# Kernel optimization log

Measured on AMD Instinct MI355X. Metric: run time of the kernel, lower is better.

## Reference

```python
import math
import jax, jax.numpy as jnp
from jax import lax


D_MODEL = 1024
BATCH = 2
SEQ = 8192
DEPTH = 2
DEC_BATCH = 128
DEC_SEQ = 8
PAST_LEN = 8192

N_A_LAYERS = DEPTH // 2
N_B_LAYERS = DEPTH - N_A_LAYERS
GLA_HEADS = 4
GLA_DK = D_MODEL // 2 // GLA_HEADS
GLA_DV = D_MODEL // GLA_HEADS
GLA_RANK = 16
GLA_TAU = 16.0
GLA_CHUNK = 64
IN_A_COLS = 2 * GLA_HEADS * GLA_DK + 2 * GLA_HEADS * GLA_DV + GLA_RANK
SWA_HEADS = 16
SWA_KV_HEADS = 4
SWA_GROUP = SWA_HEADS // SWA_KV_HEADS
SWA_HEAD_DIM = 64
WINDOW = 128
REL_BUCKETS = 32
REL_MAX_DIST = 128
D_FF = 4 * D_MODEL
PLE_DIM = 256
EPS = 1e-6


def rmsnorm(x, gain):
    xf = x.astype(jnp.float32)
    xf = xf * lax.rsqrt(jnp.mean(xf * xf, axis=-1, keepdims=True) + EPS)
    return (xf * gain.astype(jnp.float32)).astype(x.dtype)


def rel_bucket(d):
    max_exact = REL_BUCKETS // 2
    df = jnp.maximum(d, 1).astype(jnp.float32)
    large = max_exact + (jnp.log(df / max_exact) / math.log(REL_MAX_DIST / max_exact)
                         * (REL_BUCKETS - max_exact)).astype(jnp.int32)
    large = jnp.minimum(large, REL_BUCKETS - 1)
    return jnp.where(d < max_exact, d, large)


def gla_recurrence(q, k, v, lg, s0):
    b, s = q.shape[:2]
    c = GLA_CHUNK if s % GLA_CHUNK == 0 else s
    nc = s // c

    def to_chunks(t):
        return t.reshape(b, nc, c, GLA_HEADS, t.shape[-1]).transpose(1, 0, 3, 2, 4)

    causal = jnp.tril(jnp.ones((c, c), bool))[:, :, None]

    def step(state, inp):
        qc, kc, vc, lc = [t.astype(jnp.float32) for t in inp]
        bc = jnp.cumsum(lc, axis=-2)
        diff = bc[:, :, :, None, :] - bc[:, :, None, :, :]
        decay = jnp.where(causal, jnp.exp(jnp.where(causal, diff, 0.0)), 0.0)
        attn = jnp.einsum('bhid,bhjd,bhijd->bhij', qc, kc, decay)
        o = jnp.einsum('bhij,bhje->bhie', attn, vc) + jnp.einsum('bhid,bhde->bhie', qc * jnp.exp(bc), state)
        last = bc[:, :, -1:, :]
        new_state = (jnp.exp(last[:, :, 0, :])[..., None] * state
                     + jnp.einsum('bhjd,bhje->bhde', kc * jnp.exp(last - bc), vc))
        return new_state, o

    s_fin, o = lax.scan(step, s0.astype(jnp.float32),
                        (to_chunks(q), to_chunks(k), to_chunks(v), to_chunks(lg)))
    o = o.transpose(1, 0, 3, 2, 4).reshape(b, s, GLA_HEADS, GLA_DV)
    return o, s_fin


def gla_mixer(hn, s0, w_in, w_a2, b_a2, o_gain, w_out):
    b, s, _ = hn.shape
    nq = GLA_HEADS * GLA_DK
    nv = GLA_HEADS * GLA_DV
    proj = hn @ w_in
    q, k, v, g, a = jnp.split(proj, [nq, 2 * nq, 2 * nq + nv, 2 * nq + 2 * nv], axis=-1)
    lg = jax.nn.log_sigmoid((a @ w_a2 + b_a2).astype(jnp.float32)) / GLA_TAU
    o, s_fin = gla_recurrence(q.reshape(b, s, GLA_HEADS, GLA_DK) * GLA_DK ** -0.5,
                              k.reshape(b, s, GLA_HEADS, GLA_DK),
                              v.reshape(b, s, GLA_HEADS, GLA_DV),
                              lg.reshape(b, s, GLA_HEADS, GLA_DK), s0)
    o = rmsnorm(o.astype(hn.dtype), o_gain).reshape(b, s, nv)
    return (o * jax.nn.silu(g)) @ w_out, s_fin.astype(hn.dtype)


def swa_core(q, k, v, qpos, kpos, rel_bias, sinks):
    n, nq = qpos.shape
    nk = kpos.shape[1]
    d = qpos[:, :, None] - kpos[:, None, :]
    valid = (d >= 0) & (d < WINDOW) & (kpos[:, None, :] >= 0)
    bias = rel_bias.astype(jnp.float32).T[:, rel_bucket(jnp.maximum(d, 0))]
    bias = bias.reshape(SWA_KV_HEADS, SWA_GROUP, n, nq, nk).transpose(2, 0, 1, 3, 4)
    logits = jnp.einsum('bnqhgd,bnshd->bnhgqs', q, k).astype(jnp.float32) * SWA_HEAD_DIM ** -0.5 + bias
    logits = jnp.where(valid[None, :, None, None], logits, -jnp.inf)
    sink = sinks.astype(jnp.float32).reshape(SWA_KV_HEADS, SWA_GROUP)[:, :, None, None]
    m = jnp.maximum(jnp.max(logits, axis=-1, keepdims=True), sink)
    e = jnp.exp(logits - m)
    p = e / (jnp.sum(e, axis=-1, keepdims=True) + jnp.exp(sink - m))
    return jnp.einsum('bnhgqs,bnshd->bnqhgd', p.astype(v.dtype), v)


def swa_mixer(hn, k_new, v_new, past_k, past_v, w_q, w_o, sinks, rel_bias):
    b, s, _ = hn.shape
    q = (hn @ w_q).reshape(b, s, SWA_KV_HEADS, SWA_GROUP, SWA_HEAD_DIM)
    if past_k is None:
        nb = s // WINDOW
        q = q.reshape(b, nb, WINDOW, SWA_KV_HEADS, SWA_GROUP, SWA_HEAD_DIM)

        def band(t):
            tb = jnp.concatenate([jnp.zeros_like(t[:, :WINDOW]), t], axis=1)
            tb = tb.reshape(b, nb + 1, WINDOW, SWA_KV_HEADS, SWA_HEAD_DIM)
            return jnp.concatenate([tb[:, :-1], tb[:, 1:]], axis=2)

        kb, vb = band(k_new), band(v_new)
        qpos = jnp.arange(s, dtype=jnp.int32).reshape(nb, WINDOW)
        kpos = ((jnp.arange(nb, dtype=jnp.int32)[:, None] - 1) * WINDOW
                + jnp.arange(2 * WINDOW, dtype=jnp.int32)[None, :])
    else:
        n_past = past_k.shape[1]
        kb = jnp.concatenate([past_k, k_new], axis=1)[:, None]
        vb = jnp.concatenate([past_v, v_new], axis=1)[:, None]
        q = q[:, None]
        qpos = (PAST_LEN + jnp.arange(s, dtype=jnp.int32))[None]
        kpos = (PAST_LEN - n_past + jnp.arange(n_past + s, dtype=jnp.int32))[None]
    o = swa_core(q, kb, vb, qpos, kpos, rel_bias, sinks)
    return o.reshape(b, s, SWA_HEADS * SWA_HEAD_DIM) @ w_o


def sq_relu_mlp(hn, w_up, w_down):
    return jnp.square(jax.nn.relu(hn @ w_up)) @ w_down


def trunk(x, p, gla_state, past_k, past_v, w):
    h = x
    b, s, _ = x.shape
    gla_states = []
    k_sh = v_sh = None
    for i in range(DEPTH):
        hn = rmsnorm(h, w['norm_mix'][i])
        if i < N_A_LAYERS:
            y, s_fin = gla_mixer(hn, gla_state[i], w['w_in_a'][i], w['w_a2'][i], w['b_a2'][i],
                                 w['gla_o_gain'][i], w['w_out_a'][i])
            gla_states.append(s_fin)
        else:
            j = i - N_A_LAYERS
            y = swa_mixer(hn, k_sh, v_sh, past_k, past_v, w['w_q_b'][j], w['w_o_b'][j],
                          w['sinks'][j], w['rel_bias'])
        h = h + y
        h = h + sq_relu_mlp(rmsnorm(h, w['norm_mlp'][i]), w['w_up'][i], w['w_down'][i])
        gate = jax.nn.sigmoid(rmsnorm(h, w['norm_ple'][i]) @ w['w_ple_gate'][i])
        h = h + gate * (p[i] @ w['w_ple'][i])
        if i == N_A_LAYERS - 1:
            kv = rmsnorm(h, w['norm_kv']) @ w['w_kv']
            k_sh, v_sh = jnp.split(kv, 2, axis=-1)
            k_sh = k_sh.reshape(b, s, SWA_KV_HEADS, SWA_HEAD_DIM)
            v_sh = v_sh.reshape(b, s, SWA_KV_HEADS, SWA_HEAD_DIM)
    y = rmsnorm(h, w['norm_final'])
    if past_k is None:
        keep = min(WINDOW, s)
        new_k, new_v = k_sh[:, s - keep:], v_sh[:, s - keep:]
    else:
        n_past = past_k.shape[1]
        new_k = jnp.concatenate([past_k, k_sh], axis=1)[:, -n_past:]
        new_v = jnp.concatenate([past_v, v_sh], axis=1)[:, -n_past:]
    return y, jnp.stack(gla_states), new_k, new_v


def setup_inputs(seed: int = 0) -> dict:
    key = jax.random.key(seed)
    ks = iter(jax.random.split(key, 32))

    def nrm(shape, scale):
        return jax.random.normal(next(ks), shape, jnp.float32) * scale

    def gain(shape):
        return 1.0 + nrm(shape, 0.02)

    n_win = min(WINDOW, PAST_LEN)
    return {
        'x_prompt': nrm((BATCH, SEQ, D_MODEL), 1.0),
        'x_sample': nrm((DEC_BATCH, DEC_SEQ, D_MODEL), 1.0),
        'state_gla': nrm((N_A_LAYERS, DEC_BATCH, GLA_HEADS, GLA_DK, GLA_DV), 0.5),
        'cache_win_k': nrm((DEC_BATCH, n_win, SWA_KV_HEADS, SWA_HEAD_DIM), 1.0),
        'cache_win_v': nrm((DEC_BATCH, n_win, SWA_KV_HEADS, SWA_HEAD_DIM), 1.0),
        'p_prompt': nrm((DEPTH, BATCH, SEQ, PLE_DIM), 1.0),
        'p_sample': nrm((DEPTH, DEC_BATCH, DEC_SEQ, PLE_DIM), 1.0),
        'norm_mix': gain((DEPTH, D_MODEL)),
        'norm_mlp': gain((DEPTH, D_MODEL)),
        'norm_ple': gain((DEPTH, D_MODEL)),
        'norm_kv': gain((D_MODEL,)),
        'norm_final': gain((D_MODEL,)),
        'w_in_a': nrm((N_A_LAYERS, D_MODEL, IN_A_COLS), D_MODEL ** -0.5),
        'w_a2': nrm((N_A_LAYERS, GLA_RANK, GLA_HEADS * GLA_DK), GLA_RANK ** -0.5),
        'b_a2': nrm((N_A_LAYERS, GLA_HEADS * GLA_DK), 0.1),
        'gla_o_gain': gain((N_A_LAYERS, GLA_DV)),
        'w_out_a': nrm((N_A_LAYERS, GLA_HEADS * GLA_DV, D_MODEL), (GLA_HEADS * GLA_DV) ** -0.5),
        'w_kv': nrm((D_MODEL, 2 * SWA_KV_HEADS * SWA_HEAD_DIM), D_MODEL ** -0.5),
        'w_q_b': nrm((N_B_LAYERS, D_MODEL, SWA_HEADS * SWA_HEAD_DIM), D_MODEL ** -0.5),
        'w_o_b': nrm((N_B_LAYERS, SWA_HEADS * SWA_HEAD_DIM, D_MODEL), (SWA_HEADS * SWA_HEAD_DIM) ** -0.5),
        'sinks': nrm((N_B_LAYERS, SWA_HEADS), 0.5),
        'rel_bias': nrm((REL_BUCKETS, SWA_HEADS), 0.5),
        'w_up': nrm((DEPTH, D_MODEL, D_FF), D_MODEL ** -0.5),
        'w_down': nrm((DEPTH, D_FF, D_MODEL), D_FF ** -0.5),
        'w_ple': nrm((DEPTH, PLE_DIM, D_MODEL), PLE_DIM ** -0.5),
        'w_ple_gate': nrm((DEPTH, D_MODEL, D_MODEL), D_MODEL ** -0.5),
    }


def reference(x_prompt, x_sample, state_gla, cache_win_k, cache_win_v, p_prompt, p_sample,
              norm_mix, norm_mlp, norm_ple, norm_kv, norm_final,
              w_in_a, w_a2, b_a2, gla_o_gain, w_out_a,
              w_kv, w_q_b, w_o_b, sinks, rel_bias,
              w_up, w_down, w_ple, w_ple_gate):
    w = dict(norm_mix=norm_mix, norm_mlp=norm_mlp, norm_ple=norm_ple, norm_kv=norm_kv,
             norm_final=norm_final, w_in_a=w_in_a, w_a2=w_a2, b_a2=b_a2, gla_o_gain=gla_o_gain,
             w_out_a=w_out_a, w_kv=w_kv, w_q_b=w_q_b, w_o_b=w_o_b, sinks=sinks, rel_bias=rel_bias,
             w_up=w_up, w_down=w_down, w_ple=w_ple, w_ple_gate=w_ple_gate)
    b = x_prompt.shape[0]
    gla0_prompt = jnp.zeros((N_A_LAYERS, b, GLA_HEADS, GLA_DK, GLA_DV), x_prompt.dtype)
    y_prompt, state_gla_prompt, cache_win_k_prompt, cache_win_v_prompt = trunk(
        x_prompt, p_prompt, gla0_prompt, None, None, w)
    y_sample, state_gla_sample, cache_win_k_sample, cache_win_v_sample = trunk(
        x_sample, p_sample, state_gla, cache_win_k, cache_win_v, w)
    return (y_prompt, y_sample, state_gla_prompt, state_gla_sample,
            cache_win_k_prompt, cache_win_v_prompt, cache_win_k_sample, cache_win_v_sample)
```

## Files before the change

kernel.hip:

```cpp
#include <hip/hip_runtime.h>
#include <hip/hip_cooperative_groups.h>
#include <cstdio>
#include <cstdint>
namespace cg = cooperative_groups;

#define LAS __attribute__((address_space(3)))
#define GAS __attribute__((address_space(1)))
typedef unsigned short bf16_t;
typedef short bf16x8 __attribute__((ext_vector_type(8)));
typedef short s16x4 __attribute__((ext_vector_type(4)));
typedef float f32x4 __attribute__((ext_vector_type(4)));
typedef float f32x2 __attribute__((ext_vector_type(2)));
typedef unsigned u32x4 __attribute__((ext_vector_type(4)));
typedef unsigned u32x2 __attribute__((ext_vector_type(2)));

#ifndef MK_SPLIT
#define MK_SPLIT 0
#endif

constexpr int DM = 1024, SEQ = 8192, NBATCH = 2, MP = NBATCH * SEQ, SB = 128, SS = 8, MS = SB * SS, M = MP + MS, NPAN = M / 256;
constexpr int NQK = 512, NV = 1024, N_IN = 3584, FF = 4096, PLE = 256, NKVQ = 1536, IN_A_COLS = 3088;
constexpr int NCHUNK = 128, NBH = 8, NCH_ALL = NBH * NCHUNK;
constexpr float EPS = 1e-6f, LOG2E = 1.4426950408889634f;
constexpr int HID_SPLIT = 51;
// ... 16 lines not shown
constexpr size_t WS_W_O = WS_W_KVQ + (size_t)NKVQ * DM * 2;
constexpr size_t WS_XB = WS_W_O + (size_t)DM * DM * 2;
constexpr size_t WS_PB = WS_XB + (size_t)M * DM * 2;
constexpr size_t WS_R1 = WS_PB + (size_t)M * PLE * 2;
constexpr size_t R1_BYTES = (size_t)HID_SPLIT * 256 * FF * 2;
constexpr size_t WS_Q1 = WS_R1, WS_K1 = WS_Q1 + (size_t)M * NQK * 2, WS_V1 = WS_K1 + (size_t)M * NQK * 2, WS_G1 = WS_V1 + (size_t)M * NV * 2;
static_assert(WS_G1 + (size_t)M * NV * 2 == WS_R1 + R1_BYTES, "R1 map");
constexpr size_t WS_R3 = WS_R1 + R1_BYTES;
static_assert((size_t)(NPAN - HID_SPLIT) * 256 * FF * 2 == (size_t)M * DM * 2, "R3 map");
constexpr size_t WS_KVR = WS_R3 + (size_t)M * DM * 2;
constexpr size_t WS_PLQ = WS_KVR + (size_t)M * NQK * 2;
constexpr size_t WS_SSQ = WS_PLQ + (size_t)M * DM * 2;
constexpr size_t WS_DV = WS_SSQ + (size_t)2 * M * 16 * 4;
constexpr size_t WS_END = WS_DV + (size_t)NCH_ALL * 128 * 4;

__device__ __forceinline__ float bf2f(unsigned short b) { return __uint_as_float((unsigned)b << 16); }
__device__ __forceinline__ float bflo(unsigned w) { return __uint_as_float(w << 16); }
__device__ __forceinline__ float bfhi(unsigned w) { return __uint_as_float(w & 0xffff0000u); }
typedef __bf16 bf16x2_t __attribute__((ext_vector_type(2)));
__device__ __forceinline__ unsigned pk2(float lo, float hi) { const f32x2 v = {lo, hi}; const bf16x2_t b = __builtin_convertvector(v, bf16x2_t); return __builtin_bit_cast(unsigned, b); }
__device__ __forceinline__ float fexp(float x) { return __builtin_amdgcn_exp2f(x * LOG2E); }
__device__ __forceinline__ float frcp(float x) { return __builtin_amdgcn_rcpf(x); }
__device__ __forceinline__ float frsq(float x) { return __builtin_amdgcn_rsqf(x); }
__device__ __forceinline__ float fsigmoid(float x) { return frcp(1.f + fexp(-x)); }
__device__ __forceinline__ float logsig(float x) { return fminf(x, 0.f) - __logf(1.f + fexp(-fabsf(x))); }
__device__ __forceinline__ s16x4 trd(const LAS bf16_t* p) { return __builtin_bit_cast(s16x4, __builtin_amdgcn_ds_read_tr16_b64_v4i16((LAS s16x4*)p)); }
__device__ __forceinline__ bf16x8 cat8(s16x4 lo, s16x4 hi) { return (bf16x8){lo[0], lo[1], lo[2], lo[3], hi[0], hi[1], hi[2], hi[3]}; }
__device__ __forceinline__ void st_wt(float* p, float v) { __hip_atomic_store(p, v, __ATOMIC_RELAXED, __HIP_MEMORY_SCOPE_AGENT); }
__device__ __forceinline__ float wave_sum(float v) {
#pragma unroll
    for (int o = 1; o < 64; o <<= 1) v += __shfl_xor(v, o);
    return v;
}
__device__ __forceinline__ float row_r(const float* ssq, int row) {
    const f32x4* p = (const f32x4*)(ssq + (size_t)row * 16);
    const f32x4 a = p[0], b = p[1], c = p[2], d = p[3];
    const f32x4 s = (a + b) + (c + d);
    return frsq(((s.x + s.y) + (s.z + s.w)) * (1.f / 1024.f) + EPS);
}

namespace pg8 {
constexpr int BM = 256, BK = 64, HALF = 128, HTB = HALF * BK * 2, STAGE_BYTES = 8 * HTB, NXCD = 8, WGM = 8;
__host__ __device__ __forceinline__ int lds_byte(int r, int c) { const int st = (r >> 4) * 2 + (c >> 5), rr = r & 15, cc = c & 31, ob = rr * 64 + cc * 2; return st * 1024 + (ob ^ (((ob >> 9) & 1) << 5)); }
__host__ __device__ __forceinline__ void stage_rc(int b, int& R, int& C) { const int st = b / 1024, sb = b % 1024, swz = sb ^ (((sb >> 9) & 1) << 5); R = (st >> 1) * 16 + swz / 64; C = (st & 1) * 32 + (swz % 64) / 2; }
__host__ __device__ __forceinline__ int perm32(int rho) { const int n = rho >> 4, i = rho & 15; return 8 * (i >> 2) + 4 * n + (i & 3); }
struct Unit { int pm, pn; };
struct Gemm { const bf16_t* A; const bf16_t* A2; int split; const bf16_t* Bt; int M, N, K; };
struct StaticOrder {
    int nM, nN, nwg, G, c;
    __device__ void init(int M_, int N, int G_, int c_) { nM = M_ / BM; nN = N / BM; nwg = nM * nN; G = G_; c = c_; }
    __device__ bool next(int i, Unit& u) const {
        const long L = (long)i * G + c; if (L >= nwg) return false;
        int wgid = (int)L; { const int q = nwg / NXCD, r = nwg % NXCD, xcd = wgid % NXCD, off = wgid / NXCD; wgid = (xcd < r ? xcd * (q + 1) : r * (q + 1) + (xcd - r) * q) + off; }
        const int nig = WGM * nN, gid = wgid / nig, fm = gid * WGM, gsz = (nM - fm) < WGM ? (nM - fm) : WGM;
        u.pm = fm + ((wgid % nig) % gsz); u.pn = (wgid % nig) / gsz; return true;
    }
};

template <class Epi>
__device__ __forceinline__ void gemm_phase(LAS unsigned char* lds, const Gemm g, const StaticOrder& S, const Epi& E) {
    const int tid = threadIdx.x, wid = __builtin_amdgcn_readfirstlane(tid >> 6), lane = tid & 63, wr = wid >> 2, wc = wid & 3, fr = lane & 15, fq = lane >> 4;
    const int K = g.K, nt = K / BK;
    unsigned voffA[2], voffB[2];
#pragma unroll
    for (int i = 0; i < 2; ++i) { int R, C; stage_rc(tid * 16 + i * 8192, R, C); const int Rb = (R & ~31) + perm32(R & 31);
        voffA[i] = (unsigned)(R * K + C) * 2u; voffB[i] = (unsigned)(Rb * K + C) * 2u; }
    const size_t kstep = (size_t)(BK * 2);
    const size_t hstep = (size_t)HALF * K * 2;
    const size_t tstep = 2 * hstep;
// ... 102 lines not shown
        EPI_ROWLOOP { const int lr = ai * HALF + wr * 64 + m * 16 + fr, row = u.pm * BM + lr; const float r = rtab[lr];
#pragma unroll
            for (int bj = 0; bj < 2; ++bj) { f32x4 v0 = acc[ai][bj][m][0] * r, v1 = acc[ai][bj][m][1] * r;
                if (is_lg) { v0 += bb[bj][0]; v1 += bb[bj][1];
#pragma unroll
                    for (int e = 0; e < 4; ++e) { v0[e] = logsig(v0[e]) * (1.f / 16.f); v1[e] = logsig(v1[e]) * (1.f / 16.f); } }
                *(u32x4*)(base + (size_t)row * ld + col + bj * HALF) = pack8(v0, v1); } }
    }
};
template <bool FROM_X> struct EpiRes {
    const float* X0; const float* X1; const bf16_t* BB; bf16_t* XO; float* ssq_out; float sc;
    __device__ __forceinline__ const float* rsrc() const { return nullptr; }
    __device__ __forceinline__ void operator()(const f32x4 (&acc)[2][2][4][2], const Unit& u, int wr, int wc, int fr, int fq, LAS float* rtab, int tid) const {
        const int col = u.pn * BM + wc * 32 + 8 * fq;
#pragma unroll
        for (int ai = 0; ai < 2; ++ai) {
            f32x4 b0[4][2], b1[4][2]; u32x4 bw[4][2];
#pragma unroll
            for (int m = 0; m < 4; ++m) { const int row = u.pm * BM + ai * HALF + wr * 64 + m * 16 + fr;
#pragma unroll
                for (int bj = 0; bj < 2; ++bj) {
                    if (FROM_X) { const float* src = (u.pm < MP / 256 ? X0 + (size_t)row * DM : X1 + (size_t)(row - MP) * DM) + col + bj * HALF; b0[m][bj] = *(const f32x4*)src; b1[m][bj] = *(const f32x4*)(src + 4); }
                    else bw[m][bj] = *(const u32x4*)(BB + (size_t)row * DM + col + bj * HALF); } }
            if (!FROM_X) asm volatile("" ::: "memory");
#pragma unroll
            for (int m = 0; m < 4; ++m) { const int row = u.pm * BM + ai * HALF + wr * 64 + m * 16 + fr; float s = 0.f;
#pragma unroll
                for (int bj = 0; bj < 2; ++bj) {
                    if (!FROM_X) { const u32x4 w = bw[m][bj]; b0[m][bj] = (f32x4){bflo(w.x), bfhi(w.x), bflo(w.y), bfhi(w.y)}; b1[m][bj] = (f32x4){bflo(w.z), bfhi(w.z), bflo(w.w), bfhi(w.w)}; }
                    const f32x4 v0 = acc[ai][bj][m][0] * sc + b0[m][bj], v1 = acc[ai][bj][m][1] * sc + b1[m][bj];
                    *(u32x4*)(XO + (size_t)row * DM + col + bj * HALF) = pack8(v0, v1);
                    s += (v0[0] * v0[0] + v0[1] * v0[1]) + (v0[2] * v0[2] + v0[3] * v0[3]) + (v1[0] * v1[0] + v1[1] * v1[1]) + (v1[2] * v1[2] + v1[3] * v1[3]); }
                s += __shfl_xor(s, 16); s += __shfl_xor(s, 32);
                if (fq == 0) st_wt(ssq_out + (size_t)row * 16 + u.pn * 4 + wc, s); }
        }
    }
};
struct EpiUp {
    bf16_t* HA; bf16_t* HB; const float* ssq;
    __device__ __forceinline__ const float* rsrc() const { return ssq; }
    __device__ __forceinline__ void operator()(const f32x4 (&acc)[2][2][4][2], const Unit& u, int wr, int wc, int fr, int fq, LAS float* rtab, int tid) const {
        bf16_t* base = u.pm < HID_SPLIT ? HA + (size_t)u.pm * 256 * FF : HB + (size_t)(u.pm - HID_SPLIT) * 256 * FF;
        const int col = u.pn * BM + wc * 32 + 8 * fq;
        EPI_ROWLOOP { const int lr = ai * HALF + wr * 64 + m * 16 + fr; const float r = rtab[lr];
#pragma unroll
            for (int bj = 0; bj < 2; ++bj) { f32x4 v0 = acc[ai][bj][m][0] * r, v1 = acc[ai][bj][m][1] * r;
#pragma unroll
                for (int e = 0; e < 4; ++e) { const float a = fmaxf(v0[e], 0.f), b = fmaxf(v1[e], 0.f); v0[e] = a * a; v1[e] = b * b; }
                *(u32x4*)(base + (size_t)lr * FF + col + bj * HALF) = pack8(v0, v1); } }
    }
};
struct EpiPl {
    bf16_t* PL;
    __device__ __forceinline__ const float* rsrc() const { return nullptr; }
    __device__ __forceinline__ void operator()(const f32x4 (&acc)[2][2][4][2], const Unit& u, int wr, int wc, int fr, int fq, LAS float* rtab, int tid) const {
        const int col = u.pn * BM + wc * 32 + 8 * fq;
        EPI_ROWLOOP { const int row = u.pm * BM + ai * HALF + wr * 64 + m * 16 + fr;
#pragma unroll
            for (int bj = 0; bj < 2; ++bj) *(u32x4*)(PL + (size_t)row * DM + col + bj * HALF) = pack8(acc[ai][bj][m][0], acc[ai][bj][m][1]); }
    }
};
template <bool LAST> struct EpiGate {
    float* HO; const bf16_t* BB; const bf16_t* PL; bf16_t* OB; const float* ssq_in; float* ssq_out; float sc;
    __device__ __forceinline__ const float* rsrc() const { return ssq_in; }
    __device__ __forceinline__ void operator()(const f32x4 (&acc)[2][2][4][2], const Unit& u, int wr, int wc, int fr, int fq, LAS float* rtab, int tid) const {
        const int col = u.pn * BM + wc * 32 + 8 * fq;
#pragma unroll
        for (int ai = 0; ai < 2; ++ai) {
            u32x4 bw[4][2], pw[4][2];
#pragma unroll
            for (int m = 0; m < 4; ++m) { const size_t off0 = (size_t)(u.pm * BM + ai * HALF + wr * 64 + m * 16 + fr) * DM + col;
#pragma unroll
                for (int bj = 0; bj < 2; ++bj) { bw[m][bj] = *(const u32x4*)(BB + off0 + bj * HALF); pw[m][bj] = *(const u32x4*)(PL + off0 + bj * HALF); } }
#pragma unroll
            for (int m = 0; m < 4; ++m) { const int lr = ai * HALF + wr * 64 + m * 16 + fr, row = u.pm * BM + lr; const float r = rtab[lr];
                float s = 0.f;
#pragma unroll
                for (int bj = 0; bj < 2; ++bj) { const size_t off = (size_t)row * DM + col + bj * HALF; const u32x4 b_ = bw[m][bj], p_ = pw[m][bj];
                    const f32x4 b0 = {bflo(b_.x), bfhi(b_.x), bflo(b_.y), bfhi(b_.y)}, b1 = {bflo(b_.z), bfhi(b_.z), bflo(b_.w), bfhi(b_.w)};
                    const f32x4 p0 = {bflo(p_.x), bfhi(p_.x), bflo(p_.y), bfhi(p_.y)}, p1 = {bflo(p_.z), bfhi(p_.z), bflo(p_.w), bfhi(p_.w)};
                    f32x4 v0 = acc[ai][bj][m][0] * r, v1 = acc[ai][bj][m][1] * r;
#pragma unroll
                    for (int e = 0; e < 4; ++e) { v0[e] = b0[e] + fsigmoid(v0[e]) * p0[e] * sc; v1[e] = b1[e] + fsigmoid(v1[e]) * p1[e] * sc; }
                    if (LAST) { *(f32x4*)(HO + off) = v0; *(f32x4*)(HO + off + 4) = v1; }
                    else { *(u32x4*)(OB + off) = pack8(v0, v1);
                        s += (v0[0] * v0[0] + v0[1] * v0[1]) + (v0[2] * v0[2] + v0[3] * v0[3]) + (v1[0] * v1[0] + v1[1] * v1[1]) + (v1[2] * v1[2] + v1[3] * v1[3]); } }
                if (!LAST) { s += __shfl_xor(s, 16); s += __shfl_xor(s, 32); if (fq == 0) st_wt(ssq_out + (size_t)row * 16 + u.pn * 4 + wc, s); } }
        }
    }
};
struct EpiKvq {
    bf16_t* KV; bf16_t* Qb; const float* ssq; float *CKP, *CVP, *CKS, *CVS;
    __device__ __forceinline__ const float* rsrc() const { return ssq; }
    __device__ __forceinline__ void operator()(const f32x4 (&acc)[2][2][4][2], const Unit& u, int wr, int wc, int fr, int fq, LAS float* rtab, int tid) const {
        const int pn = u.pn, c = wc * 32 + 8 * fq;
        EPI_ROWLOOP { const int lr = ai * HALF + wr * 64 + m * 16 + fr, row = u.pm * BM + lr; const float r = rtab[lr];
            float* cdst = nullptr;
            if (pn < 2) {
                if (row < MP) { const int b = row >> 13, t = row & (SEQ - 1); if (t >= SEQ - 128) cdst = (pn == 0 ? CKP : CVP) + ((size_t)(b * 128 + t - (SEQ - 128)) * 256 + c); }
                else { const int rs = row - MP, sb = rs >> 3, i = rs & 7; cdst = (pn == 0 ? CKS : CVS) + ((size_t)(sb * 128 + 120 + i) * 256 + c); }
            }
            bf16_t* dst = pn < 2 ? KV + (size_t)row * 512 + pn * 256 + c : Qb + (size_t)row * DM + (pn - 2) * 256 + c;
#pragma unroll
            for (int bj = 0; bj < 2; ++bj) { const f32x4 v0 = acc[ai][bj][m][0] * r, v1 = acc[ai][bj][m][1] * r;
                *(u32x4*)(dst + bj * HALF) = pack8(v0, v1);
                if (cdst) { *(f32x4*)(cdst + bj * HALF) = v0; *(f32x4*)(cdst + bj * HALF + 4) = v1; } } }
    }
};
}


namespace mg {
constexpr int KT = 256, LDT = KT + 8, TILE_B = 64 * LDT * 2;
template <class Epi>
__device__ __forceinline__ void mini_gemm(LAS unsigned char* lds, const bf16_t* A  , const bf16_t* Bt  , int N, int K, int G, int bx, const Epi& E) {
    const int tid = threadIdx.x, lane = tid & 63, wave = __builtin_amdgcn_readfirstlane(tid >> 6), l15 = lane & 15, g = lane >> 4;
    const int rt = wave & 3, chh = wave >> 2, nk = K / KT, units = 16 * (N / 64);
    LAS float* red = (LAS float*)(lds + 4 * TILE_B);
    for (int u = bx; u < units; u += G) {
        const int rm = u & 15, cn = u >> 4;
        const bf16_t* Ag = A + (size_t)(rm * 64) * K; const bf16_t* Bg = Bt + (size_t)(cn * 64) * K;
        u32x4 ra0[4], rb0[4], ra1[4], rb1[4];
#define MG_LOAD(ra, rb, kt) do { _Pragma("unroll") for (int i = 0; i < 4; ++i) { const int c = tid + 512 * i, row = c >> 5, ch = c & 31; \
            ra[i] = *(const u32x4*)(Ag + (size_t)row * K + (kt) * KT + ch * 8); rb[i] = *(const u32x4*)(Bg + (size_t)row * K + (kt) * KT + ch * 8); } } while (0)
#define MG_STORE(ra, rb, b) do { _Pragma("unroll") for (int i = 0; i < 4; ++i) { const int c = tid + 512 * i, row = c >> 5, ch = c & 31; \
            *(LAS u32x4*)(lds + (b) * 2 * TILE_B + (row * LDT + ch * 8) * 2) = ra[i]; *(LAS u32x4*)(lds + (b) * 2 * TILE_B + TILE_B + (row * LDT + ch * 8) * 2) = rb[i]; } } while (0)
#define MG_COMPUTE(b) do { const LAS bf16_t* Al = (const LAS bf16_t*)(lds + (b) * 2 * TILE_B); const LAS bf16_t* Bl = (const LAS bf16_t*)(lds + (b) * 2 * TILE_B + TILE_B); \
            _Pragma("unroll") for (int ks = 0; ks < KT / 32; ++ks) { const bf16x8 Af = *(const LAS bf16x8*)(Al + (16 * rt + l15) * LDT + 32 * ks + 8 * g); \
                _Pragma("unroll") for (int t = 0; t < 2; ++t) { const bf16x8 Bf = *(const LAS bf16x8*)(Bl + (16 * (2 * chh + t) + l15) * LDT + 32 * ks + 8 * g); \
                    acc[t] = __builtin_amdgcn_mfma_f32_16x16x32_bf16(Bf, Af, acc[t], 0, 0, 0); } } } while (0)
        f32x4 acc[2] = {(f32x4){0.f, 0.f, 0.f, 0.f}, (f32x4){0.f, 0.f, 0.f, 0.f}};
#define MG_BAR() do { asm volatile("s_waitcnt lgkmcnt(0)" ::: "memory"); __builtin_amdgcn_s_barrier(); asm volatile("" ::: "memory"); } while (0)
        MG_LOAD(ra0, rb0, 0); if (nk > 1) MG_LOAD(ra1, rb1, 1);
        MG_STORE(ra0, rb0, 0); MG_BAR();
        for (int kt = 0; kt < nk; kt += 2) {
            if (kt + 2 < nk) MG_LOAD(ra0, rb0, kt + 2);
            MG_COMPUTE(0);
            if (kt + 1 < nk) MG_STORE(ra1, rb1, 1);
            MG_BAR();
            if (kt + 1 < nk) {
                if (kt + 3 < nk) MG_LOAD(ra1, rb1, kt + 3);
                MG_COMPUTE(1);
                if (kt + 2 < nk) MG_STORE(ra0, rb0, 0);
                MG_BAR();
            }
        }
#undef MG_BAR
        const int row = MP + rm * 64 + 16 * rt + l15; float s = 0.f;
#pragma unroll
        for (int t = 0; t < 2; ++t) { const f32x4 o = E(row, cn * 64 + 16 * (2 * chh + t) + 4 * g, acc[t]); s += (o[0] * o[0] + o[1] * o[1]) + (o[2] * o[2] + o[3] * o[3]); }
        if (Epi::SSQ) { s += __shfl_xor(s, 16); s += __shfl_xor(s, 32); if (g == 0) red[(16 * rt + l15) * 2 + chh] = s;
            __syncthreads();
            if (tid < 64) st_wt(E.ssq_out + (size_t)(MP + rm * 64 + tid) * 16 + cn, red[tid * 2] + red[tid * 2 + 1]);
            __syncthreads(); }
#undef MG_LOAD
#undef MG_STORE
#undef MG_COMPUTE
    }
}
__device__ __forceinline__ u32x2 pack4(const f32x4 v) { u32x2 w; w.x = pk2(v[0], v[1]); w.y = pk2(v[2], v[3]); return w; }
template <bool FROM_X> struct MRes {
    static constexpr bool SSQ = true; const float* X1; const bf16_t* BB; bf16_t* XO; float* ssq_out; float sc;
    __device__ __forceinline__ f32x4 operator()(int row, int col, const f32x4 v) const {
        f32x4 b; if (FROM_X) b = *(const f32x4*)(X1 + (size_t)(row - MP) * DM + col); else { const u32x2 w = *(const u32x2*)(BB + (size_t)row * DM + col); b = (f32x4){bflo(w.x), bfhi(w.x), bflo(w.y), bfhi(w.y)}; }
        const f32x4 o = b + v * sc; *(u32x2*)(XO + (size_t)row * DM + col) = pack4(o); return o; }
};
struct MPl { static constexpr bool SSQ = false; bf16_t* PL; float* ssq_out;
    __device__ __forceinline__ f32x4 operator()(int row, int col, const f32x4 v) const { *(u32x2*)(PL + (size_t)row * DM + col) = pack4(v); return v; } };
struct MUp { static constexpr bool SSQ = false; bf16_t* HS  ; const float* ssq; float* ssq_out;
    __device__ __forceinline__ f32x4 operator()(int row, int col, const f32x4 v) const { const float r = row_r(ssq, row); f32x4 o;
#pragma unroll
        for (int e = 0; e < 4; ++e) { const float a = fmaxf(v[e] * r, 0.f); o[e] = a * a; }
        *(u32x2*)(HS + (size_t)(row - MP) * FF + col) = pack4(o); return o; } };
template <bool LAST> struct MGate { static constexpr bool SSQ = !LAST; float* HO; const bf16_t* BB; const bf16_t* PL; bf16_t* OB; const float* ssq_in; float* ssq_out; float sc;
    __device__ __forceinline__ f32x4 operator()(int row, int col, const f32x4 v) const { const float r = row_r(ssq_in, row); const size_t off = (size_t)row * DM + col;
        const u32x2 bw = *(const u32x2*)(BB + off), pw = *(const u32x2*)(PL + off);
        const f32x4 b = {bflo(bw.x), bfhi(bw.x), bflo(bw.y), bfhi(bw.y)}, p = {bflo(pw.x), bfhi(pw.x), bflo(pw.y), bfhi(pw.y)}; f32x4 o;
#pragma unroll
        for (int e = 0; e < 4; ++e) o[e] = b[e] + fsigmoid(v[e] * r) * p[e] * sc;
        if (LAST) *(f32x4*)(HO + off) = o; else *(u32x2*)(OB + off) = pack4(o); return o; } };
}

constexpr int NWAVES = 8, NTHREADS = 512;
constexpr int RING_BYTES = 131072, LDS_BYTES = 147456;
struct Args { const float* in[26]; float* out; unsigned char* ws; int ph_lo, ph_hi; };

// ... 17 lines not shown
        *(u32x4*)(J.dst + (size_t)(n0 + n) * J.kk + k0 + 8 * c) = o; }
    asm volatile("s_waitcnt lgkmcnt(0)" ::: "memory");
}

constexpr int T128 = 144, T256 = 272, TP = 80;
#define LDS_BAR() do { asm volatile("s_waitcnt lgkmcnt(0)" ::: "memory"); __builtin_amdgcn_s_barrier(); asm volatile("" ::: "memory"); } while (0)
struct GlaRegs { u32x4 lg[2], v[4], k[2], q[2]; };
template <bool WITH_Q, bool DO_LKQ = true, bool DO_V = true>
__device__ __forceinline__ void gla_fetch(GlaRegs& R, int item, const bf16_t* Q1, const bf16_t* K1, const bf16_t* V1, const bf16_t* LGp, int tid) {
    const int bh = item >> 7, c = item & 127, b = bh >> 2, h = bh & 3; const size_t row0 = (size_t)b * SEQ + c * 64;
    if (DO_LKQ) {
#pragma unroll
        for (int i = 0; i < 2; ++i) { const int x = tid + NTHREADS * i, j = x >> 4, d8 = (x & 15) * 8; const size_t off = (row0 + j) * NQK + h * 128 + d8;
            R.lg[i] = *(const u32x4*)(LGp + off); R.k[i] = *(const u32x4*)(K1 + off); if (WITH_Q) R.q[i] = *(const u32x4*)(Q1 + off); } }
    if (DO_V) {
#pragma unroll
        for (int i = 0; i < 4; ++i) { const int x = tid + NTHREADS * i, j = x >> 5, e8 = (x & 31) * 8; R.v[i] = *(const u32x4*)(V1 + (row0 + j) * NV + h * 256 + e8); } }
}
__device__ __forceinline__ void gla_stage_lg_v(const GlaRegs& R, LAS float* bc, LAS bf16_t* vt, int tid) {
#pragma unroll
    for (int i = 0; i < 2; ++i) { const int x = tid + NTHREADS * i, j = x >> 4, d8 = (x & 15) * 8; const u32x4 w = R.lg[i];
        *(LAS f32x4*)(bc + j * 128 + d8) = (f32x4){bflo(w.x), bfhi(w.x), bflo(w.y), bfhi(w.y)}; *(LAS f32x4*)(bc + j * 128 + d8 + 4) = (f32x4){bflo(w.z), bfhi(w.z), bflo(w.w), bfhi(w.w)}; }
#pragma unroll
    for (int i = 0; i < 4; ++i) { const int x = tid + NTHREADS * i, j = x >> 5, e8 = (x & 31) * 8; *(LAS u32x4*)(vt + j * T256 + e8) = R.v[i]; }
    LDS_BAR();
    if (tid < 128) { float s = 0.f;
#pragma unroll 8
        for (int j = 0; j < 64; ++j) { s += bc[j * 128 + tid]; bc[j * 128 + tid] = s; } }
    LDS_BAR();
}
constexpr int NSUP = 32, NSUP_ALL = NBH * NSUP;
template <bool OUT>
__device__ __forceinline__ void gla_super_phase(LAS unsigned char* lds, int G, int bx, const bf16_t* Q1, const bf16_t* K1, const bf16_t* V1, const bf16_t* G1, const bf16_t* LGp, bf16_t* US, float* DVS,
                                                const float* ogain, bf16_t* OG, int tid, int lane, int wave) {
    LAS float* bc = (LAS float*)lds;
    LAS bf16_t* Pm = (LAS bf16_t*)lds;
    LAS bf16_t* qt = (LAS bf16_t*)(lds + 32768);
    LAS bf16_t* kt = qt + 64 * T128;
    LAS bf16_t* kd = kt + 64 * T128;
    LAS bf16_t* vt = kd + 64 * T128;
    LAS float* red = (LAS float*)(lds + 32768 + 3 * 64 * T128 * 2 + 64 * T256 * 2);
    LAS float* em = red + 512;
    LAS float* dvl = em + 128;
    const int l15 = lane & 15, g = lane >> 4, q = l15 >> 2, p = l15 & 3;
    f32x4 gn[2] = {(f32x4){0.f, 0.f, 0.f, 0.f}, (f32x4){0.f, 0.f, 0.f, 0.f}};
    if (OUT) {
#pragma unroll
        for (int t = 0; t < 2; ++t) gn[t] = *(const f32x4*)(ogain + 16 * (2 * wave + t) + 4 * g); }
    GlaRegs R;
    if (bx < NSUP_ALL) gla_fetch<OUT>(R, (bx >> 5) * NCHUNK + (bx & 31) * 4, Q1, K1, V1, LGp, tid);
    for (int item = bx; item < NSUP_ALL; item += G) {
        const int bh = item >> 5, sc = item & 31, b = bh >> 2, h = bh & 3;
        f32x4 S[8][2];
        if (OUT) {
#pragma unroll
            for (int dt = 0; dt < 8; ++dt)
#pragma unroll
                for (int t = 0; t < 2; ++t) { const u32x2 w = *(const u32x2*)(US + ((size_t)item * 256 + 16 * (2 * wave + t) + l15) * 128 + 16 * dt + 4 * g); S[dt][t] = (f32x4){bflo(w.x), bfhi(w.x), bflo(w.y), bfhi(w.y)}; }
        } else {
#pragma unroll
            for (int dt = 0; dt < 8; ++dt) { S[dt][0] = (f32x4){0.f, 0.f, 0.f, 0.f}; S[dt][1] = (f32x4){0.f, 0.f, 0.f, 0.f}; } }
        float lsum = 0.f;
        for (int cc = 0; cc < 4; ++cc) {
            const int c = sc * 4 + cc; const size_t row0 = (size_t)b * SEQ + c * 64;
            gla_stage_lg_v(R, bc, vt, tid);
#pragma unroll
            for (int i = 0; i < 2; ++i) { const int x = tid + NTHREADS * i, j = x >> 4, d8 = (x & 15) * 8; const u32x4 wk = R.k[i];
// ... 52 lines not shown
                }
#pragma unroll
                for (int ti = 0; ti < 4; ++ti) { float s = 0.f;
#pragma unroll
                    for (int t = 0; t < 2; ++t) s += (o[ti][t][0] * o[ti][t][0] + o[ti][t][1] * o[ti][t][1]) + (o[ti][t][2] * o[ti][t][2] + o[ti][t][3] * o[ti][t][3]);
                    s += __shfl_xor(s, 16); s += __shfl_xor(s, 32);
                    if (g == 0) red[(16 * ti + l15) * 8 + wave] = s; }
                LDS_BAR();
#pragma unroll
                for (int ti = 0; ti < 4; ++ti) { const int i = 16 * ti + l15; const f32x4 r0 = *(LAS f32x4*)(red + i * 8), r1 = *(LAS f32x4*)(red + i * 8 + 4);
                    const float rms = frsq(((r0.x + r0.y) + (r0.z + r0.w) + (r1.x + r1.y) + (r1.z + r1.w)) * (1.f / 256.f) + EPS);
#pragma unroll
                    for (int t = 0; t < 2; ++t) { const size_t off = (row0 + i) * NV + h * 256 + 16 * (2 * wave + t) + 4 * g; const u32x2 gw_ = *(const u32x2*)(G1 + off);
                        const f32x4 gv = {bflo(gw_.x), bfhi(gw_.x), bflo(gw_.y), bfhi(gw_.y)}; f32x4 ov;
#pragma unroll
                        for (int r = 0; r < 4; ++r) ov[r] = o[ti][t][r] * rms * gn[t][r] * gv[r] * fsigmoid(gv[r]);
                        u32x2 w; w.x = pk2(ov[0], ov[1]); w.y = pk2(ov[2], ov[3]); *(u32x2*)(OG + off) = w; } }
            }
            if (nxt_ >= 0) gla_fetch<OUT, false, true>(R, nxt_, Q1, K1, V1, LGp, tid);
#pragma unroll
            for (int dt = 0; dt < 8; ++dt) { const f32x4 dvv = *(LAS f32x4*)(dvl + 16 * dt + 4 * g); S[dt][0] *= dvv; S[dt][1] *= dvv; }
#pragma unroll
            for (int ks = 0; ks < 2; ++ks) {
                bf16x8 Bf[2];
#pragma unroll
                for (int t = 0; t < 2; ++t) { const LAS bf16_t* a0 = vt + (32 * ks + 8 * g + q) * T256 + 16 * (2 * wave + t) + 4 * p; Bf[t] = cat8(trd(a0), trd(a0 + 4 * T256)); }
#pragma unroll
                for (int dt = 0; dt < 8; ++dt) { const LAS bf16_t* a0 = kd + (32 * ks + 8 * g + q) * T128 + 16 * dt + 4 * p; const bf16x8 Af = cat8(trd(a0), trd(a0 + 4 * T128));
#pragma unroll
                    for (int t = 0; t < 2; ++t) S[dt][t] = __builtin_amdgcn_mfma_f32_16x16x32_bf16(Af, Bf[t], S[dt][t], 0, 0, 0); }
            }
            LDS_BAR();
        }
        if (!OUT) {
#pragma unroll
            for (int dt = 0; dt < 8; ++dt)
#pragma unroll
                for (int t = 0; t < 2; ++t) { u32x2 w; w.x = pk2(S[dt][t][0], S[dt][t][1]); w.y = pk2(S[dt][t][2], S[dt][t][3]);
                    *(u32x2*)(US + ((size_t)item * 256 + 16 * (2 * wave + t) + l15) * 128 + 16 * dt + 4 * g) = w; }
            if (tid < 128) DVS[(size_t)item * 128 + tid] = fexp(lsum);
        }
    }
}
template <int NSTEP>
__device__ __forceinline__ void gla_scan(bf16_t* UT, const float* DV, float* state_out, int gtid, int gthreads) {
    for (int idx = gtid; idx < NBH * 256 * 64; idx += gthreads) {
        const int bh = idx >> 14, rem = idx & 16383, e = rem >> 6, dp = rem & 63;
        unsigned* base = (unsigned*)UT + (size_t)bh * NSTEP * 16384 + e * 64 + dp;
        const float* dv = DV + (size_t)bh * NSTEP * 128 + 2 * dp;
        float s0 = 0.f, s1 = 0.f;
        for (int c0 = 0; c0 < NSTEP; c0 += 32) {
            unsigned uu[32]; f32x2 dd[32];
#pragma unroll
            for (int k = 0; k < 32; ++k) { uu[k] = base[(size_t)(c0 + k) * 16384]; dd[k] = *(const f32x2*)(dv + (size_t)(c0 + k) * 128); }
#pragma unroll
            for (int k = 0; k < 32; ++k) { base[(size_t)(c0 + k) * 16384] = pk2(s0, s1); s0 = dd[k].x * s0 + bflo(uu[k]); s1 = dd[k].y * s1 + bfhi(uu[k]); }
        }
        float* so = state_out + ((size_t)bh * 128 + 2 * dp) * 256 + e;
        st_wt(so, s0); st_wt(so + 256, s1);
    }
}
__device__ __forceinline__ void gla_sample_pair(LAS unsigned char* lds, int base_item, const bf16_t* Q1, const bf16_t* K1, const bf16_t* V1, const bf16_t* G1, const bf16_t* LGp,
                                                const float* S0in, float* Sout, const float* ogain, bf16_t* OG, int tid) {
    const int hb = tid >> 8, t = tid & 255, item = base_item + hb, sb = item >> 2, h = item & 3; const size_t r0 = (size_t)MP + sb * 8;
    LAS float* qaT = (LAS float*)(lds + hb * 16384);
    LAS float* qsT = qaT + 1024, *kdT = qsT + 1024, *dvs = kdT + 1024, *att = dvs + 128, *red = att + 64;
    if (t < 128) { const int d = t; float bcv[8], s = 0.f;
#pragma unroll
        for (int i = 0; i < 8; ++i) { s += bf2f(LGp[(r0 + i) * NQK + h * 128 + d]); bcv[i] = s; }
#pragma unroll
        for (int i = 0; i < 8; ++i) { const float qv = bf2f(Q1[(r0 + i) * NQK + h * 128 + d]), kv = bf2f(K1[(r0 + i) * NQK + h * 128 + d]);
            qaT[d * 8 + i] = qv * fexp(bcv[i] - bcv[7]); qsT[d * 8 + i] = qv * fexp(bcv[i]); kdT[d * 8 + i] = kv * fexp(bcv[7] - bcv[i]); }
        dvs[d] = fexp(bcv[7]); }
    __syncthreads();
    if (t < 64) { const int i = t >> 3, j = t & 7; float s = 0.f;
        for (int d = 0; d < 128; ++d) s += qaT[d * 8 + i] * kdT[d * 8 + j];
        att[t] = (j <= i) ? s : 0.f; }
    __syncthreads();
    const int e = t; float v[8], o[8];
#pragma unroll
    for (int j = 0; j < 8; ++j) { v[j] = bf2f(V1[(r0 + j) * NV + h * 256 + e]); o[j] = 0.f; }
    const float* S0 = S0in + ((size_t)item * 128) * 256 + e; float* SO = Sout + ((size_t)item * 128) * 256 + e;
    for (int d0 = 0; d0 < 128; d0 += 32) { float sv[32];
#pragma unroll
        for (int k = 0; k < 32; ++k) sv[k] = __builtin_nontemporal_load(S0 + (size_t)(d0 + k) * 256);
#pragma unroll
        for (int k = 0; k < 32; ++k) { const int d = d0 + k; const f32x4 qa = *(LAS f32x4*)(qsT + d * 8), qb = *(LAS f32x4*)(qsT + d * 8 + 4), ka = *(LAS f32x4*)(kdT + d * 8), kb = *(LAS f32x4*)(kdT + d * 8 + 4);
            o[0] += qa.x * sv[k]; o[1] += qa.y * sv[k]; o[2] += qa.z * sv[k]; o[3] += qa.w * sv[k]; o[4] += qb.x * sv[k]; o[5] += qb.y * sv[k]; o[6] += qb.z * sv[k]; o[7] += qb.w * sv[k];
            __builtin_nontemporal_store(dvs[d] * sv[k] + ((ka.x * v[0] + ka.y * v[1]) + (ka.z * v[2] + ka.w * v[3])) + ((kb.x * v[4] + kb.y * v[5]) + (kb.z * v[6] + kb.w * v[7])), SO + (size_t)d * 256); }
    }
#pragma unroll
    for (int i = 0; i < 8; ++i)
// ... 255 lines not shown
        X(w_ple, DM, PLE, DM, (bf16_t*)(ws + WS_W_P0), (const float*)nullptr, 1.f) \
        X(w_ple + (size_t)PLE * DM, DM, PLE, DM, (bf16_t*)(ws + WS_W_P1), (const float*)nullptr, 1.f) \
        X(w_kv, 512, DM, 512, W_KVQ, norm_kv, 1.f) \
        X(w_q_b, DM, DM, DM, W_KVQ + (size_t)512 * DM, norm_mix + DM, 0.125f * LOG2E)                          \
        X(w_o_b, DM, DM, DM, W_O, (const float*)nullptr, 1.f)
#define TJ_COUNT(W, LDW, KK, NCOLS, DST, GAIN, SCALE) + ((KK) / 64) * ((NCOLS) / 32)
        constexpr int TJ_TOTAL = 0 TJ_LIST(TJ_COUNT);
#define TJ_DECODE(WP, LDW, KK, NCOLS, DSTP, GAINP, SCALEV) if (!done_ && r_ < ((KK) / 64) * ((NCOLS) / 32)) { jt_.src = (WP); jt_.ldw = (LDW); jt_.kk = (KK); jt_.nblk = (NCOLS) / 32; jt_.dst = (DSTP); jt_.gain = (GAINP); jt_.scale = (SCALEV); jt_.item = r_; done_ = true; } else if (!done_) r_ -= ((KK) / 64) * ((NCOLS) / 32);
#define TJ_GET(JOUT, it) do { int r_ = (it); bool done_ = false; TJob jt_; jt_.src = nullptr; jt_.ldw = 0; jt_.kk = 0; jt_.nblk = 1; jt_.dst = nullptr; jt_.gain = nullptr; jt_.scale = 1.f; jt_.item = 0; TJ_LIST(TJ_DECODE) JOUT = jt_; } while (0)
        { float ra_[32], rb_[32]; TJob Ja, Jb; int it = gw;
          if (it < TJ_TOTAL) { TJ_GET(Ja, it); p0_tload(Ja, ra_, lane); }
          while (it < TJ_TOTAL) {
              const int it1 = it + NGW; if (it1 < TJ_TOTAL) { TJ_GET(Jb, it1); p0_tload(Jb, rb_, lane); }
              p0_tfinish(Ja, ra_, scr, lane);
              if (it1 >= TJ_TOTAL) break;
              const int it2 = it1 + NGW; if (it2 < TJ_TOTAL) { TJ_GET(Ja, it2); p0_tload(Ja, ra_, lane); }
              p0_tfinish(Jb, rb_, scr, lane);
              it = it2; } }
#undef TJ_LIST
#undef TJ_COUNT
#undef TJ_DECODE
#undef TJ_GET
        for (int idx = bx * NTHREADS + tid; idx < 512 * 128; idx += G * NTHREADS) { const int n = idx >> 7, k8 = (idx & 127) * 8; float wa[16];
#pragma unroll
            for (int r = 0; r < 16; ++r) wa[r] = w_a2[r * 512 + n];
            float o8[8];
#pragma unroll
            for (int kk = 0; kk < 8; ++kk) { const float* wr_ = w_in_a + (size_t)(k8 + kk) * IN_A_COLS + 3072; float s = 0.f;
#pragma unroll
                for (int r = 0; r < 16; ++r) s += wr_[r] * wa[r];
                o8[kk] = s * norm_mix[k8 + kk]; }
            u32x4 o; o.x = pk2(o8[0], o8[1]); o.y = pk2(o8[2], o8[3]); o.z = pk2(o8[4], o8[5]); o.w = pk2(o8[6], o8[7]);
            *(u32x4*)(W_IN + (size_t)(3072 + n) * DM + k8) = o; }
        for (int m0 = gw * 4; m0 < M; m0 += NGW * 4) { f32x4 v[4][4]; float s[4];
#pragma unroll
            for (int q = 0; q < 4; ++q) { const int m = m0 + q; const float* xr = m < MP ? x_prompt + (size_t)m * DM : x_sample + (size_t)(m - MP) * DM;
#pragma unroll
                for (int j = 0; j < 4; ++j) v[q][j] = *((const f32x4*)xr + lane + 64 * j); }
#pragma unroll
            for (int q = 0; q < 4; ++q) { const int m = m0 + q; float ss = 0.f;
#pragma unroll
                for (int j = 0; j < 4; ++j) { ss += (v[q][j].x * v[q][j].x + v[q][j].y * v[q][j].y) + (v[q][j].z * v[q][j].z + v[q][j].w * v[q][j].w);
                    u32x2 w; w.x = pk2(v[q][j].x, v[q][j].y); w.y = pk2(v[q][j].z, v[q][j].w); *((u32x2*)(XB + (size_t)m * DM) + lane + 64 * j) = w; }
                s[q] = wave_sum(ss);
                if (lane < 16) SSQ0[(size_t)m * 16 + lane] = lane == 0 ? s[q] : 0.f; } }
        for (int m0 = gw * 8; m0 < M; m0 += NGW * 8) { f32x4 v[8];
#pragma unroll
            for (int q = 0; q < 8; ++q) { const int m = m0 + q; v[q] = *((const f32x4*)(m < MP ? p_prompt + (size_t)m * PLE : p_sample + (size_t)(m - MP) * PLE) + lane); }
#pragma unroll
            for (int q = 0; q < 8; ++q) { u32x2 w; w.x = pk2(v[q].x, v[q].y); w.y = pk2(v[q].z, v[q].w); *((u32x2*)(PB + (size_t)(m0 + q) * PLE) + lane) = w; } }
    }
    SEAM(0);
    if (IN(1)) { pg8::Gemm g{XB, XB, NPAN, W_IN, M, N_IN, DM}; pg8::StaticOrder S; S.init(M, N_IN, G, bx);
        pg8::EpiIn E{Q1, K1, V1, G1, KVR, SSQ0, b_a2}; pg8::gemm_phase(lds, g, S, E); }
    SEAM(1);
    if (IN(2)) {
        for (int base = bx * 2; base < SB * 4; base += G * 2) gla_sample_pair(lds, base, Q1, K1, V1, G1, KVR, state_gla, out + O_SS, gla_o_gain, R3, tid);
        gla_super_phase<false>(lds, G, bx, nullptr, K1, V1, nullptr, KVR, UT, DV, nullptr, nullptr, tid, lane, wave);
    }
    SEAM(2);
    if (IN(3)) gla_scan<NSUP>(UT, DV, out + O_SP, bx * NTHREADS + tid, G * NTHREADS);
    SEAM(3);
    if (IN(4)) { gla_super_phase<true>(lds, G, bx, Q1, K1, V1, G1, KVR, UT, nullptr, gla_o_gain, R3, tid, lane, wave); }
    SEAM(4);
    if (IN(5)) {
        { pg8::Gemm g{R3, R3, NPAN, W_OUT, MP, DM, DM}; pg8::StaticOrder S; S.init(MP, DM, G, bx); pg8::EpiRes<false> E{nullptr, nullptr, XB, XB, SSQ1, 1.f}; pg8::gemm_phase(lds, g, S, E); }
        { pg8::Gemm g{PB, PB, NPAN, (const bf16_t*)(ws + WS_W_P0), MP, DM, PLE}; pg8::StaticOrder S; S.init(MP, DM, G, bx); pg8::EpiPl E{PLQ}; pg8::gemm_phase(lds, g, S, E); }
        { mg::MRes<false> E{nullptr, XB, XB, SSQ1, 1.f}; mg::mini_gemm(lds, R3 + (size_t)MP * DM, W_OUT, DM, DM, G, bx, E); }
        { mg::MPl E{PLQ, nullptr}; mg::mini_gemm(lds, PB + (size_t)MP * PLE, (const bf16_t*)(ws + WS_W_P0), DM, PLE, G, bx, E); }
    }
    SEAM(5);
    if (IN(6)) { { pg8::Gemm g{XB, XB, NPAN, (const bf16_t*)(ws + WS_W_UP0), MP, FF, DM}; pg8::StaticOrder S; S.init(MP, FF, G, bx); pg8::EpiUp E{HIDA, R3, SSQ1}; pg8::gemm_phase(lds, g, S, E); }
        { mg::MUp E{HIDS, SSQ1, nullptr}; mg::mini_gemm(lds, XB + (size_t)MP * DM, (const bf16_t*)(ws + WS_W_UP0), FF, DM, G, bx, E); } }
    SEAM(6);
    if (IN(7)) { { pg8::Gemm g{HIDA, R3, HID_SPLIT, (const bf16_t*)(ws + WS_W_DN0), MP, DM, FF}; pg8::StaticOrder S; S.init(MP, DM, G, bx); pg8::EpiRes<false> E{nullptr, nullptr, XB, XB, SSQ0, 1.f}; pg8::gemm_phase(lds, g, S, E); }
        { mg::MRes<false> E{nullptr, XB, XB, SSQ0, 1.f}; mg::mini_gemm(lds, HIDS, (const bf16_t*)(ws + WS_W_DN0), DM, FF, G, bx, E); } }
    SEAM(7);
    if (IN(8)) { { pg8::Gemm g{XB, XB, NPAN, (const bf16_t*)(ws + WS_W_G0), MP, DM, DM}; pg8::StaticOrder S; S.init(MP, DM, G, bx); pg8::EpiGate<false> E{nullptr, XB, PLQ, H3B, SSQ0, SSQ1, 1.f}; pg8::gemm_phase(lds, g, S, E); }
        { mg::MGate<false> E{nullptr, XB, PLQ, H3B, SSQ0, SSQ1, 1.f}; mg::mini_gemm(lds, XB + (size_t)MP * DM, (const bf16_t*)(ws + WS_W_G0), DM, DM, G, bx, E); } }
    SEAM(8);
    if (IN(9)) { pg8::Gemm g{H3B, H3B, NPAN, W_KVQ, M, NKVQ, DM}; pg8::StaticOrder S; S.init(M, NKVQ, G, bx);
        pg8::EpiKvq E{KVR, PLQ, SSQ1, out + O_CKP, out + O_CVP, out + O_CKS, out + O_CVS}; pg8::gemm_phase(lds, g, S, E); }
    SEAM(9);
    if (IN(10)) {
        const AttnP AP{KVR, PLQ, R3, cache_k, cache_v, out + O_CKS, out + O_CVS, sinks, rel_bias};
        { AttnRegs AR; int buf = 0;
          if (bx < 1024) { attn_load(bx, AP, AR, tid); attn_stage(lds, bx, AP, AR, tid); }
          LDS_BAR();
          for (int it = bx; it < 1024; it += G) { const int nx = it + G;
              if (nx < 1024) attn_load(nx, AP, AR, tid);
              attn_compute(lds + buf * ATT_BUF, it, AP, lane, wave);
              if (nx < 1024) attn_stage(lds + (buf ^ 1) * ATT_BUF, nx, AP, AR, tid);
              LDS_BAR(); buf ^= 1; } }
        for (int m0 = gw * 8; m0 < M; m0 += NGW * 8) { f32x4 v[8];
#pragma unroll
            for (int q = 0; q < 8; ++q) { const int m = m0 + q; v[q] = *((const f32x4*)(m < MP ? p_prompt + (size_t)(MP + m) * PLE : p_sample + (size_t)(MS + m - MP) * PLE) + lane); }
// ... 116 lines not shown
```

Measured before the change: 1.310 ms.

## Transpose SSQ partials layout, emit GLA final state from output phase

The per-row sum-of-squares partials buffer changes from a row-major [row][16] layout to a panel-major [pn][row][4] layout, and GEMM epilogues now write it with plain stores instead of agent-scope atomic stores. The final GLA prompt state is no longer written by the scan phase but by the last superchunk of the output phase, taken from its register accumulators. The input-prep loop is remapped so each block handles 64 contiguous rows. The aim is to cut scattered strided stores and atomic write overhead, at the cost of relying on the grid barrier for visibility of non-atomic stores and a changed state-write path that must match the earlier values.

```diff
diff --git a/kernel.hip b/kernel.hip
--- a/kernel.hip
+++ b/kernel.hip
@@ -72,9 +72,9 @@
     for (int o = 1; o < 64; o <<= 1) v += __shfl_xor(v, o);
     return v;
 }
+__device__ __forceinline__ size_t ssq_idx(int pn, int row, int wc) { return ((size_t)pn * M + row) * 4 + wc; }
 __device__ __forceinline__ float row_r(const float* ssq, int row) {
-    const f32x4* p = (const f32x4*)(ssq + (size_t)row * 16);
-    const f32x4 a = p[0], b = p[1], c = p[2], d = p[3];
+    const f32x4 a = *(const f32x4*)(ssq + ssq_idx(0, row, 0)), b = *(const f32x4*)(ssq + ssq_idx(1, row, 0)), c = *(const f32x4*)(ssq + ssq_idx(2, row, 0)), d = *(const f32x4*)(ssq + ssq_idx(3, row, 0));
     const f32x4 s = (a + b) + (c + d);
     return frsq(((s.x + s.y) + (s.z + s.w)) * (1.f / 1024.f) + EPS);
 }
@@ -243,7 +243,7 @@
                     *(u32x4*)(XO + (size_t)row * DM + col + bj * HALF) = pack8(v0, v1);
                     s += (v0[0] * v0[0] + v0[1] * v0[1]) + (v0[2] * v0[2] + v0[3] * v0[3]) + (v1[0] * v1[0] + v1[1] * v1[1]) + (v1[2] * v1[2] + v1[3] * v1[3]); }
                 s += __shfl_xor(s, 16); s += __shfl_xor(s, 32);
-                if (fq == 0) st_wt(ssq_out + (size_t)row * 16 + u.pn * 4 + wc, s); }
+                if (fq == 0) ssq_out[ssq_idx(u.pn, row, wc)] = s; }
         }
     }
 };
@@ -296,7 +296,7 @@
                     if (LAST) { *(f32x4*)(HO + off) = v0; *(f32x4*)(HO + off + 4) = v1; }
                     else { *(u32x4*)(OB + off) = pack8(v0, v1);
                         s += (v0[0] * v0[0] + v0[1] * v0[1]) + (v0[2] * v0[2] + v0[3] * v0[3]) + (v1[0] * v1[0] + v1[1] * v1[1]) + (v1[2] * v1[2] + v1[3] * v1[3]); } }
-                if (!LAST) { s += __shfl_xor(s, 16); s += __shfl_xor(s, 32); if (fq == 0) st_wt(ssq_out + (size_t)row * 16 + u.pn * 4 + wc, s); } }
+                if (!LAST) { s += __shfl_xor(s, 16); s += __shfl_xor(s, 32); if (fq == 0) ssq_out[ssq_idx(u.pn, row, wc)] = s; } }
         }
     }
 };
@@ -362,7 +362,7 @@
         for (int t = 0; t < 2; ++t) { const f32x4 o = E(row, cn * 64 + 16 * (2 * chh + t) + 4 * g, acc[t]); s += (o[0] * o[0] + o[1] * o[1]) + (o[2] * o[2] + o[3] * o[3]); }
         if (Epi::SSQ) { s += __shfl_xor(s, 16); s += __shfl_xor(s, 32); if (g == 0) red[(16 * rt + l15) * 2 + chh] = s;
             __syncthreads();
-            if (tid < 64) st_wt(E.ssq_out + (size_t)(MP + rm * 64 + tid) * 16 + cn, red[tid * 2] + red[tid * 2 + 1]);
+            if (tid < 64) st_wt(E.ssq_out + ssq_idx(cn >> 2, MP + rm * 64 + tid, cn & 3), red[tid * 2] + red[tid * 2 + 1]);
             __syncthreads(); }
 #undef MG_LOAD
 #undef MG_STORE
@@ -446,7 +446,7 @@
 constexpr int NSUP = 32, NSUP_ALL = NBH * NSUP;
 template <bool OUT>
 __device__ __forceinline__ void gla_super_phase(LAS unsigned char* lds, int G, int bx, const bf16_t* Q1, const bf16_t* K1, const bf16_t* V1, const bf16_t* G1, const bf16_t* LGp, bf16_t* US, float* DVS,
-                                                const float* ogain, bf16_t* OG, int tid, int lane, int wave) {
+                                                const float* ogain, bf16_t* OG, float* SOUT, int tid, int lane, int wave) {
     LAS float* bc = (LAS float*)lds;
     LAS bf16_t* Pm = (LAS bf16_t*)lds;
     LAS bf16_t* qt = (LAS bf16_t*)(lds + 32768);
@@ -565,6 +565,17 @@
             }
             LDS_BAR();
         }
+        if (OUT && sc == NSUP - 1) {
+            float* so = SOUT + (size_t)bh * 128 * 256 + (size_t)(4 * g) * 256 + 32 * wave + l15;
+#pragma unroll
+            for (int dt = 0; dt < 8; ++dt) {
+#pragma unroll
+                for (int t = 0; t < 2; ++t)
+#pragma unroll
+                    for (int r = 0; r < 4; ++r) so[r * 256 + 16 * t] = S[dt][t][r];
+                so += 16 * 256; asm volatile("" : "+v"(so));
+            }
+        }
         if (!OUT) {
 #pragma unroll
             for (int dt = 0; dt < 8; ++dt)
@@ -589,8 +600,7 @@
 #pragma unroll
             for (int k = 0; k < 32; ++k) { base[(size_t)(c0 + k) * 16384] = pk2(s0, s1); s0 = dd[k].x * s0 + bflo(uu[k]); s1 = dd[k].y * s1 + bfhi(uu[k]); }
         }
-        float* so = state_out + ((size_t)bh * 128 + 2 * dp) * 256 + e;
-        st_wt(so, s0); st_wt(so + 256, s1);
+        (void)state_out;
     }
 }
 __device__ __forceinline__ void gla_sample_pair(LAS unsigned char* lds, int base_item, const bf16_t* Q1, const bf16_t* K1, const bf16_t* V1, const bf16_t* G1, const bf16_t* LGp,
@@ -912,7 +922,9 @@
                 o8[kk] = s * norm_mix[k8 + kk]; }
             u32x4 o; o.x = pk2(o8[0], o8[1]); o.y = pk2(o8[2], o8[3]); o.z = pk2(o8[4], o8[5]); o.w = pk2(o8[6], o8[7]);
             *(u32x4*)(W_IN + (size_t)(3072 + n) * DM + k8) = o; }
-        for (int m0 = gw * 4; m0 < M; m0 += NGW * 4) { f32x4 v[4][4]; float s[4];
+        for (int grp = bx; grp < M / 64; grp += G)
+#pragma unroll 1
+          for (int half = 0; half < 2; ++half) { const int m0 = 64 * grp + 8 * wave + 4 * half; f32x4 v[4][4]; float s[4];
 #pragma unroll
             for (int q = 0; q < 4; ++q) { const int m = m0 + q; const float* xr = m < MP ? x_prompt + (size_t)m * DM : x_sample + (size_t)(m - MP) * DM;
 #pragma unroll
@@ -923,7 +935,7 @@
                 for (int j = 0; j < 4; ++j) { ss += (v[q][j].x * v[q][j].x + v[q][j].y * v[q][j].y) + (v[q][j].z * v[q][j].z + v[q][j].w * v[q][j].w);
                     u32x2 w; w.x = pk2(v[q][j].x, v[q][j].y); w.y = pk2(v[q][j].z, v[q][j].w); *((u32x2*)(XB + (size_t)m * DM) + lane + 64 * j) = w; }
                 s[q] = wave_sum(ss);
-                if (lane < 16) SSQ0[(size_t)m * 16 + lane] = lane == 0 ? s[q] : 0.f; } }
+                if (lane < 4) *(f32x4*)(SSQ0 + ssq_idx(lane, m, 0)) = (f32x4){lane == 0 ? s[q] : 0.f, 0.f, 0.f, 0.f}; } }
         for (int m0 = gw * 8; m0 < M; m0 += NGW * 8) { f32x4 v[8];
 #pragma unroll
             for (int q = 0; q < 8; ++q) { const int m = m0 + q; v[q] = *((const f32x4*)(m < MP ? p_prompt + (size_t)m * PLE : p_sample + (size_t)(m - MP) * PLE) + lane); }
@@ -936,12 +948,12 @@
     SEAM(1);
     if (IN(2)) {
         for (int base = bx * 2; base < SB * 4; base += G * 2) gla_sample_pair(lds, base, Q1, K1, V1, G1, KVR, state_gla, out + O_SS, gla_o_gain, R3, tid);
-        gla_super_phase<false>(lds, G, bx, nullptr, K1, V1, nullptr, KVR, UT, DV, nullptr, nullptr, tid, lane, wave);
+        gla_super_phase<false>(lds, G, bx, nullptr, K1, V1, nullptr, KVR, UT, DV, nullptr, nullptr, nullptr, tid, lane, wave);
     }
     SEAM(2);
     if (IN(3)) gla_scan<NSUP>(UT, DV, out + O_SP, bx * NTHREADS + tid, G * NTHREADS);
     SEAM(3);
-    if (IN(4)) { gla_super_phase<true>(lds, G, bx, Q1, K1, V1, G1, KVR, UT, nullptr, gla_o_gain, R3, tid, lane, wave); }
+    if (IN(4)) { gla_super_phase<true>(lds, G, bx, Q1, K1, V1, G1, KVR, UT, nullptr, gla_o_gain, R3, out + O_SP, tid, lane, wave); }
     SEAM(4);
     if (IN(5)) {
         { pg8::Gemm g{R3, R3, NPAN, W_OUT, MP, DM, DM}; pg8::StaticOrder S; S.init(MP, DM, G, bx); pg8::EpiRes<false> E{nullptr, nullptr, XB, XB, SSQ1, 1.f}; pg8::gemm_phase(lds, g, S, E); }
```

Result: no change. 1.288 ms (-1.7%).
